# Kernel tuning notes

Hardware: AMD Instinct MI355X
Metric: run time of the kernel (lower is better)

The kernel has to match this reference:

```python
import jax, jax.numpy as jnp
from jax import lax

D_MODEL = 2048
BATCH = 1
SEQ = 16384
DEPTH = 4
DEC_BATCH = 32
DEC_SEQ = 64
PAST_LEN = 4096

CHUNK = 64
N_MIXERS = 3
N_A = (DEPTH + 2) // 3
N_B = (DEPTH + 1) // 3
N_C = DEPTH // 3
NORM_EPS = 1e-5
D_FF = 4 * D_MODEL

ATTN_HEADS = 32
ATTN_KV_HEADS = 4
ATTN_GROUP = ATTN_HEADS // ATTN_KV_HEADS
HEAD_DIM = D_MODEL // ATTN_HEADS
WINDOW = 128
WINDOW_CHUNKS = WINDOW // CHUNK
ROT_DIM = HEAD_DIM // 4
ROPE_THETA = 500000.0
QKV_DIM = (ATTN_HEADS + 2 * ATTN_KV_HEADS) * HEAD_DIM

RET_HEADS = 8
RET_DK = D_MODEL // RET_HEADS
RET_DV = 2 * RET_DK
RET_THETA = 10000.0
RET_GN_EPS = 1e-5
RET_IN_DIM = 2 * RET_HEADS * RET_DK + 2 * RET_HEADS * RET_DV

RWKV_HS = 64
RWKV_HEADS = D_MODEL // RWKV_HS
DECAY_LORA = 96
AAA_LORA = 96
GATE_LORA = 256
RWKV_GN_EPS = 64e-5


f32 = jnp.float32


def rmsnorm(x, g):
    xf = x.astype(f32)
    y = xf * lax.rsqrt(jnp.mean(xf * xf, axis=-1, keepdims=True) + NORM_EPS)
    return (y * g).astype(x.dtype)


def rope(x, pos, rot_dim, theta):
    half = rot_dim // 2
    inv = theta ** (-jnp.arange(half, dtype=f32) / half)
    ang = pos.astype(f32)[:, None] * inv[None, :]
    cos = jnp.cos(ang)[:, None, :]
    sin = jnp.sin(ang)[:, None, :]
    xf = x.astype(f32)
    x1, x2 = xf[..., :half], xf[..., half:rot_dim]
    out = jnp.concatenate([x1 * cos - x2 * sin, x2 * cos + x1 * sin, xf[..., rot_dim:]], axis=-1)
    return out.astype(x.dtype)


def sq_relu_mlp(h, w_up, w_down):
    return jnp.square(jax.nn.relu(h @ w_up)) @ w_down


def attn_qkv(h, w_qkv, pos):
    B, T, _ = h.shape
    qkv = h @ w_qkv
    qd, kd = ATTN_HEADS * HEAD_DIM, ATTN_KV_HEADS * HEAD_DIM
    q = qkv[..., :qd].reshape(B, T, ATTN_HEADS, HEAD_DIM)
    k = qkv[..., qd:qd + kd].reshape(B, T, ATTN_KV_HEADS, HEAD_DIM)
    v = qkv[..., qd + kd:].reshape(B, T, ATTN_KV_HEADS, HEAD_DIM)
    return rope(q, pos, ROT_DIM, ROPE_THETA), rope(k, pos, ROT_DIM, ROPE_THETA), v


def sink_attend(q, k, v, sinks, mask):
    s = jnp.einsum('bnqkgd,bnskd->bnkgqs', q, k).astype(f32) * (HEAD_DIM ** -0.5)
    if mask is not None:
        s = jnp.where(mask, s, -jnp.inf)
    sink = jnp.broadcast_to(sinks.astype(f32).reshape(ATTN_KV_HEADS, ATTN_GROUP, 1, 1), s.shape[:-1] + (1,))
    p = jax.nn.softmax(jnp.concatenate([s, sink], axis=-1), axis=-1)[..., :-1]
    return jnp.einsum('bnkgqs,bnskd->bnqkgd', p.astype(v.dtype), v)


def attn_prompt(h, w_qkv, sinks, w_o):
    B, T, _ = h.shape
    nc = T // CHUNK
    q, k, v = attn_qkv(h, w_qkv, jnp.arange(T))
    qc = q.reshape(B, nc, CHUNK, ATTN_KV_HEADS, ATTN_GROUP, HEAD_DIM)

    def band(x):
        xp = jnp.concatenate([jnp.zeros((B, WINDOW, ATTN_KV_HEADS, HEAD_DIM), x.dtype), x], axis=1)
        xp = xp.reshape(B, nc + WINDOW_CHUNKS, CHUNK, ATTN_KV_HEADS, HEAD_DIM)
        return jnp.concatenate([xp[:, j:j + nc] for j in range(WINDOW_CHUNKS + 1)], axis=2)

    kb, vb = band(k), band(v)
    key_chunk = jnp.arange(nc)[:, None] + jnp.arange((WINDOW_CHUNKS + 1) * CHUNK)[None, :] // CHUNK - WINDOW_CHUNKS
    mask = (key_chunk >= 0)[None, :, None, None, None, :]
    o = sink_attend(qc, kb, vb, sinks, mask).reshape(B, T, ATTN_HEADS * HEAD_DIM)
    return o @ w_o, k[:, -WINDOW:], v[:, -WINDOW:]


def attn_sample(h, cache_k, cache_v, w_qkv, sinks, w_o):
    B, T, _ = h.shape
    q, k, v = attn_qkv(h, w_qkv, PAST_LEN + jnp.arange(T))
    k_all = jnp.concatenate([cache_k.astype(k.dtype), k], axis=1)
    v_all = jnp.concatenate([cache_v.astype(v.dtype), v], axis=1)
    qc = q.reshape(B, 1, T, ATTN_KV_HEADS, ATTN_GROUP, HEAD_DIM)
    o = sink_attend(qc, k_all[:, None], v_all[:, None], sinks, None).reshape(B, T, ATTN_HEADS * HEAD_DIM)
    return o @ w_o, k_all[:, -WINDOW:], v_all[:, -WINDOW:]


def ret_project(h, w_in, pos):
    B, T, _ = h.shape
    proj = h @ w_in
    qd, vd = RET_HEADS * RET_DK, RET_HEADS * RET_DV
    q = proj[..., :qd].reshape(B, T, RET_HEADS, RET_DK)
    k = proj[..., qd:2 * qd].reshape(B, T, RET_HEADS, RET_DK)
    v = proj[..., 2 * qd:2 * qd + vd].reshape(B, T, RET_HEADS, RET_DV)
    g = proj[..., 2 * qd + vd:]
    q = rope(q, pos, RET_DK, RET_THETA)
    k = rope(k, pos, RET_DK, RET_THETA) * (RET_DK ** -0.5)
    return q, k, v, g


def retention_chunk(S, q, k, v):
    L = q.shape[1]
    lg = jnp.log1p(-jnp.exp2(-5.0 - jnp.arange(RET_HEADS, dtype=f32)))
    idx = jnp.arange(L, dtype=f32)
    diff = idx[:, None] - idx[None, :]
    decay = jnp.where(diff >= 0, jnp.exp(lg[:, None, None] * jnp.maximum(diff, 0.0)[None]), 0.0)
    qf, kf, vf = q.astype(f32), k.astype(f32), v.astype(f32)
    scores = jnp.einsum('blhd,bmhd->bhlm', qf, kf) * decay[None]
    xi = jnp.exp(lg[None, :] * (idx + 1.0)[:, None])
    zeta = jnp.exp(lg[None, :] * (L - 1.0 - idx)[:, None])
    o = jnp.einsum('bhlm,bmhe->blhe', scores, vf) + jnp.einsum('blhd,bhde->blhe', qf * xi[None, :, :, None], S)
    S_new = jnp.exp(lg * L)[None, :, None, None] * S + jnp.einsum('blhd,blhe->bhde', kf * zeta[None, :, :, None], vf)
    return S_new, o


def ret_output(o, g, gn_w, w_o):
    B, T = o.shape[:2]
    mu = jnp.mean(o, axis=-1, keepdims=True)
    var = jnp.mean(jnp.square(o - mu), axis=-1, keepdims=True)
    on = ((o - mu) * lax.rsqrt(var + RET_GN_EPS)).reshape(B, T, RET_HEADS * RET_DV) * gn_w
    return (jax.nn.silu(g.astype(f32)) * on).astype(g.dtype) @ w_o


def retention_prompt(h, w_in, gn_w, w_o):
    B, T, _ = h.shape
    nc = T // CHUNK
    q, k, v, g = ret_project(h, w_in, jnp.arange(T))
    to_chunks = lambda x: jnp.moveaxis(x.reshape((B, nc, CHUNK) + x.shape[2:]), 1, 0)
    S0 = jnp.zeros((B, RET_HEADS, RET_DK, RET_DV), f32)
    S, o = lax.scan(lambda s, qkv: retention_chunk(s, *qkv), S0, (to_chunks(q), to_chunks(k), to_chunks(v)))
    o = jnp.moveaxis(o, 0, 1).reshape(B, T, RET_HEADS, RET_DV)
    return ret_output(o, g, gn_w, w_o), S.astype(h.dtype)


def retention_sample(h, S_prev, w_in, gn_w, w_o):
    T = h.shape[1]
    q, k, v, g = ret_project(h, w_in, PAST_LEN + jnp.arange(T))
    S, o = retention_chunk(S_prev.astype(f32), q, k, v)
    return ret_output(o, g, gn_w, w_o), S.astype(S_prev.dtype)


def rwkv_mix(h, shift_prev, S0, mu, w_rkv, w_o, w0, w1, w2, a0, a1, a2, g1, g2, k_k, k_a, r_k, ln_w, ln_b):
    B, T, D = h.shape
    x_prev = jnp.concatenate([shift_prev[:, None].astype(h.dtype), h[:, :-1]], axis=1)
    xx = x_prev - h
    lerp = lambda i: h + xx * mu[i]
    r = lerp(0) @ w_rkv[0]
    k = lerp(2) @ w_rkv[1]
    v = lerp(3) @ w_rkv[2]
    w_log = -jax.nn.softplus(-(w0 + jnp.tanh(lerp(1) @ w1) @ w2).astype(f32)) - 0.5
    a = jax.nn.sigmoid((a0 + (lerp(4) @ a1) @ a2).astype(f32))
    g = jax.nn.sigmoid(lerp(5) @ g1) @ g2
    heads = lambda x: x.astype(f32).reshape(B, T, RWKV_HEADS, RWKV_HS)
    per_head = lambda p: p.astype(f32).reshape(RWKV_HEADS, RWKV_HS)
    r, k, v, a = heads(r), heads(k), heads(v), heads(a)
    decay = jnp.exp(-jnp.exp(heads(w_log)))
    kk = k * per_head(k_k)
    kk = kk / jnp.maximum(jnp.sqrt(jnp.sum(kk * kk, axis=-1, keepdims=True)), 1e-12)
    k = k * (1.0 + (a - 1.0) * per_head(k_a))

    def step(S, inp):
        r_t, k_t, v_t, w_t, kk_t, a_t = inp
        S = (S * w_t[:, :, None, :]
             + jnp.einsum('bhvk,bhk->bhv', S, -kk_t)[..., None] * (kk_t * a_t)[:, :, None, :]
             + v_t[..., None] * k_t[:, :, None, :])
        return S, jnp.einsum('bhvk,bhk->bhv', S, r_t)

    xs = tuple(jnp.moveaxis(t, 1, 0) for t in (r, k, v, decay, kk, a))
    S, o = lax.scan(step, S0.astype(f32), xs)
    o = jnp.moveaxis(o, 0, 1)
    mu_o = jnp.mean(o, axis=-1, keepdims=True)
    var_o = jnp.mean(jnp.square(o - mu_o), axis=-1, keepdims=True)
    on = ((o - mu_o) * lax.rsqrt(var_o + RWKV_GN_EPS)).reshape(B, T, D) * ln_w + ln_b
    bonus = (jnp.sum(r * k * r_k.astype(f32), axis=-1, keepdims=True) * v).reshape(B, T, D)
    out = ((on + bonus) * g.astype(f32)).astype(h.dtype) @ w_o
    return out, h[:, -1], S.astype(S0.dtype)


def setup_inputs(seed: int = 0) -> dict:
    key = jax.random.key(seed)
    ks = iter(jax.random.split(key, 48))

    def nrm(shape, scale):
        return jax.random.normal(next(ks), shape, f32) * scale

    def gain(shape):
        return 1.0 + nrm(shape, 0.02)

    D = D_MODEL
    return {
        'x_prompt': nrm((BATCH, SEQ, D), 1.0),
        'x_sample': nrm((DEC_BATCH, DEC_SEQ, D), 1.0),
        'cache_attn_k': nrm((N_A, DEC_BATCH, WINDOW, ATTN_KV_HEADS, HEAD_DIM), 1.0),
        'cache_attn_v': nrm((N_A, DEC_BATCH, WINDOW, ATTN_KV_HEADS, HEAD_DIM), 1.0),
        'state_ret': nrm((N_B, DEC_BATCH, RET_HEADS, RET_DK, RET_DV), 1.0),
        'state_rwkv': nrm((N_C, DEC_BATCH, RWKV_HEADS, RWKV_HS, RWKV_HS), 0.2),
        'state_rwkv_shift': nrm((N_C, DEC_BATCH, D), 1.0),
        'norm_mix': gain((DEPTH, D)),
        'norm_mlp': gain((DEPTH, D)),
        'norm_final': gain((D,)),
        'attn_w_qkv': nrm((N_A, D, QKV_DIM), D ** -0.5),
        'attn_sinks': nrm((N_A, ATTN_HEADS), 1.0),
        'attn_w_o': nrm((N_A, ATTN_HEADS * HEAD_DIM, D), (ATTN_HEADS * HEAD_DIM) ** -0.5),
        'ret_w_in': nrm((N_B, D, RET_IN_DIM), D ** -0.5),
        'ret_gn_w': gain((N_B, RET_HEADS * RET_DV)),
        'ret_w_o': nrm((N_B, RET_HEADS * RET_DV, D), (RET_HEADS * RET_DV) ** -0.5),
        'rwkv_mu': jax.random.uniform(next(ks), (N_C, 6, D), f32),
        'rwkv_w_rkv': nrm((N_C, 3, D, D), D ** -0.5),
        'rwkv_w_o': nrm((N_C, D, D), D ** -0.5),
        'rwkv_w0': -2.0 + nrm((N_C, D), 0.5),
        'rwkv_w1': nrm((N_C, D, DECAY_LORA), D ** -0.5),
        'rwkv_w2': nrm((N_C, DECAY_LORA, D), 0.5 * DECAY_LORA ** -0.5),
        'rwkv_a0': nrm((N_C, D), 0.1),
# ... rest of the reference not shown
```

## Files before the change

kernel.hip:

```cpp
#include <hip/hip_runtime.h>
#include <cstdio>
#include <cstdint>

#ifndef MK_PER_PHASE
#define MK_PER_PHASE 0
#endif

#define GAS __attribute__((address_space(1)))
#define LAS __attribute__((address_space(3)))
#define DI __device__ __forceinline__
typedef unsigned short bf16_t;
typedef short bf16x8 __attribute__((ext_vector_type(8)));
typedef short s16x4 __attribute__((ext_vector_type(4)));
typedef float f32x2 __attribute__((ext_vector_type(2)));
typedef float f32x4 __attribute__((ext_vector_type(4)));
typedef float f32x16 __attribute__((ext_vector_type(16)));
typedef unsigned u32x2 __attribute__((ext_vector_type(2)));
typedef unsigned u32x4 __attribute__((ext_vector_type(4)));
typedef __bf16 bf16x2_t __attribute__((ext_vector_type(2)));
typedef GAS unsigned gu32;

DI unsigned pk2(float lo, float hi) { f32x2 v = {lo, hi}; bf16x2_t b = __builtin_convertvector(v, bf16x2_t); return __builtin_bit_cast(unsigned, b); }
DI float bf2f(unsigned short u) { return __builtin_bit_cast(float, (unsigned)u << 16); }
DI float bflo(unsigned u) { return __builtin_bit_cast(float, u << 16); }
// ... 29 lines not shown
constexpr int NCHP = SEQ / 64, NCH = M / 64;
constexpr int DFF = 8192;
constexpr int AH = 32, AKV = 4, AHD = 64, AQKV = 2560, AWIN = 128;
constexpr int RH = 8, RDK = 256, RDV = 512, RIN = 12288, RVD = RH * RDV;
constexpr int WH = 32, WN = 64;
constexpr float NORM_EPS = 1e-5f;

namespace pg8 {
#define PG8_LAS __attribute__((address_space(3)))
#define PG8_GAS __attribute__((address_space(1)))
constexpr int BM = 256, BK = 64, HALF = 128, HTB = HALF * BK * 2  , STAGE_BYTES = 8 * HTB, NXCD = 8, WGM = 8;
__host__ __device__ __forceinline__ int lds_byte(int r, int c) { const int st = (r >> 4) * 2 + (c >> 5), rr = r & 15, cc = c & 31, ob = rr * 64 + cc * 2; return st * 1024 + (ob ^ (((ob >> 9) & 1) << 5)); }
__host__ __device__ __forceinline__ void stage_rc(int b, int& R, int& C) { const int st = b / 1024, sb = b % 1024, swz = sb ^ (((sb >> 9) & 1) << 5); R = (st >> 1) * 16 + swz / 64; C = (st & 1) * 32 + (swz % 64) / 2; }
__host__ __device__ __forceinline__ int perm32(int rho) { const int n = rho >> 4, i = rho & 15; return 8 * (i >> 2) + 4 * n + (i & 3); }

struct Unit { int pm, pn, z, i, ks; };
struct Gemm { const bf16_t* A; const bf16_t* Bt; int M, N, K; size_t zA, zB; };
constexpr int SK_LDS_OFF = 163840 - 512 + 320 + 96;

struct Order {
    int nM, nN, nz, per, G, c; long tot;
    __device__ __forceinline__ void init(int M, int N, int nz_, int G_, int c_) { nM = M / BM; nN = N / BM; nz = nz_; per = nM * nN; G = G_; c = c_; tot = (long)per * nz; }
    __device__ __forceinline__ bool split_ok() const { const int rem = per % G; return nz == 1 && rem > 0 && rem * 4 == G; }
    __device__ __forceinline__ void init_full_rounds(int M, int N, int G_, int c_) { init(M, N, 1, G_, c_); if (split_ok()) tot = (long)(per / G) * G; }
    __device__ __forceinline__ void map(long L, Unit& u) const {
        u.z = (int)(L / per); int wgid = (int)(L % per);
        { const int q = per / NXCD, r = per % NXCD, xcd = wgid % NXCD, off = wgid / NXCD; wgid = (xcd < r ? xcd * (q + 1) : r * (q + 1) + (xcd - r) * q) + off; }
        const int nig = WGM * nN, gid = wgid / nig, fm = gid * WGM, gsz = (nM - fm) < WGM ? (nM - fm) : WGM;
        u.pm = fm + ((wgid % nig) % gsz); u.pn = (wgid % nig) / gsz;
    }
    __device__ __forceinline__ bool next(int i, Unit& u) const {
        const long L = (long)i * G + c; if (L >= tot) return false;
        u.i = i; u.ks = 0; map(L, u); return true;
    }
};
struct OrderSK {
    Order o; int G, c;
    __device__ __forceinline__ void init(int M, int N, int G_, int c_) { o.init(M, N, 1, G_, c_); G = G_; c = c_; }
    __device__ __forceinline__ bool next(int i, Unit& u) const {
        if (i != 0 || !o.split_ok()) return false;
        const int rem = G >> 2; u.i = o.per / G; u.ks = c / rem; o.map((long)u.i * G + c % rem, u); return true;
    }
};
template <class Epi, bool ALIGN_EPI = true, bool SP2 = true, bool SPLITK = false, class Ord = Order>
__device__ __forceinline__ void gemm_phase(PG8_LAS unsigned char* lds, const Gemm g, const Ord& S, const Epi& E, int wave_id) {
    const int wid = wave_id, lane = lane_now(), tid = wid * 64 + lane, wr = wid >> 2, wc = wid & 3, fr = lane & 15, fq = lane >> 4;
    const int K = g.K; int nt = SPLITK ? K / BK / 4 : K / BK;
    if constexpr (SPLITK) asm volatile("" : "+s"(nt));
    unsigned voffA[2], voffB[2];
#pragma unroll
    for (int i = 0; i < 2; ++i) { int R, C; stage_rc(tid * 16 + i * 8192, R, C); const int Rb = Epi::PERM ? ((R & ~31) + perm32(R & 31)) : R;
        voffA[i] = (unsigned)(R * K + C) * 2u; voffB[i] = (unsigned)(Rb * K + C) * 2u; }
    const size_t kstep = (size_t)(BK * 2);
    const size_t hstep = (size_t)HALF * K * 2;
    const size_t tstep = 2 * hstep;
    const unsigned ldsw = (unsigned)wid * 1024u;
    const int aoff = lds_byte(wr * 64 + fr, fq * 8), boff = lds_byte(wc * 32 + fr, fq * 8);
#define PG8_SA(b, h) (((b) * 2 + (h)) * HTB)
#define PG8_SB(b, h) ((4 + (b) * 2 + (h)) * HTB)
#define PG8_STAGE(bufoff, gbase, voff) do { _Pragma("unroll") for (int _i = 0; _i < 2; ++_i) \
        __builtin_amdgcn_global_load_lds((const unsigned*)((const char*)(gbase) + (voff)[_i]), (PG8_LAS unsigned*)(lds + (bufoff) + ldsw + _i * 8192), 16, 0, 0); } while (0)
#define PG8_LDA(dst, b, h) do { _Pragma("unroll") for (int m = 0; m < 4; ++m) _Pragma("unroll") for (int k = 0; k < 2; ++k) dst[m][k] = *(const PG8_LAS bf16x8*)(lds + PG8_SA(b, h) + aoff + m * 2048 + k * 1024); } while (0)
#define PG8_LDB(dst, b, h) do { _Pragma("unroll") for (int n = 0; n < 2; ++n) _Pragma("unroll") for (int k = 0; k < 2; ++k) dst[n][k] = *(const PG8_LAS bf16x8*)(lds + PG8_SB(b, h) + boff + n * 2048 + k * 1024); } while (0)
#define PG8_MMA(ai, bj, At, Bt) do { __builtin_amdgcn_s_setprio(1); _Pragma("unroll") for (int m = 0; m < 4; ++m) _Pragma("unroll") for (int n = 0; n < 2; ++n) _Pragma("unroll") for (int k = 0; k < 2; ++k) \
        acc[ai][bj][m][n] = __builtin_amdgcn_mfma_f32_16x16x32_bf16(Bt[n][k], At[m][k], acc[ai][bj][m][n], 0, 0, 0); __builtin_amdgcn_s_setprio(0); } while (0)
#define PG8_WAIT_V(n) asm volatile("s_waitcnt vmcnt(" #n ")" ::: "memory")
#define PG8_WAIT_L(n) asm volatile("s_waitcnt lgkmcnt(" #n ")" ::: "memory")
#define PG8_BAR __builtin_amdgcn_s_barrier()
#define PG8_SCHED __builtin_amdgcn_sched_barrier(0)
    Unit cur, nxt; int ui = 0;
    if (!S.next(0, cur)) return;
    f32x4 acc[2][2][4][2];
#pragma unroll
    for (int a = 0; a < 2; ++a)
#pragma unroll
        for (int b = 0; b < 2; ++b)
#pragma unroll
            for (int m = 0; m < 4; ++m)
#pragma unroll
                for (int n = 0; n < 2; ++n) acc[a][b][m][n] = (f32x4){0.f, 0.f, 0.f, 0.f};
    bf16x8 At[4][2], B0[2][2], B1[2][2];
#define PG8_KOFF(u) (SPLITK ? (size_t)(u).ks * (size_t)nt * kstep : (size_t)0)
    const char* cA = (const char*)g.A + (size_t)cur.z * g.zA + (size_t)cur.pm * tstep + PG8_KOFF(cur); const char* cB = (const char*)g.Bt + (size_t)cur.z * g.zB + (size_t)cur.pn * tstep + PG8_KOFF(cur);
    if constexpr (SP2) {
        PG8_STAGE(PG8_SB(0, 0), cB, voffB); PG8_STAGE(PG8_SB(0, 1), cB + hstep, voffB); PG8_STAGE(PG8_SA(0, 0), cA, voffA); PG8_STAGE(PG8_SA(0, 1), cA + hstep, voffA);
        if (wr == 1) PG8_BAR;
        PG8_WAIT_V(2); PG8_BAR;
        PG8_STAGE(PG8_SB(1, 0), cB + kstep, voffB); PG8_STAGE(PG8_SA(1, 0), cA + kstep, voffA); PG8_STAGE(PG8_SB(1, 1), cB + hstep + kstep, voffB);
        PG8_WAIT_V(6); PG8_BAR;
    } else {
        PG8_STAGE(PG8_SB(0, 0), cB, voffB); PG8_STAGE(PG8_SA(0, 0), cA, voffA); PG8_STAGE(PG8_SB(0, 1), cB + hstep, voffB); PG8_STAGE(PG8_SA(0, 1), cA + hstep, voffA);
        if (wr == 1) PG8_BAR;
        PG8_WAIT_V(4); PG8_BAR;
        PG8_STAGE(PG8_SB(1, 0), cB + kstep, voffB); PG8_STAGE(PG8_SA(1, 0), cA + kstep, voffA); PG8_STAGE(PG8_SB(1, 1), cB + hstep + kstep, voffB);
        PG8_WAIT_V(6); PG8_BAR;
    }
    for (;;) {
// ... 139 lines not shown
                sq += __shfl_xor(sq, 16); sq += __shfl_xor(sq, 32);
                if (fq == 0) SS[(size_t)row * 32 + u.pn * 4 + wc] = sq; }
    }
};
struct EpiSlab {
    static constexpr bool PERM = true;
    const LAS unsigned* skp; int slot;
    DI void operator()(const f32x4 (&acc)[2][2][4][2], const Unit& u, int wr, int wc, int fr, int fq) const {
        int tid2 = (wr * 4 + wc) * 64 + lane_now(); asm volatile("" : "+v"(tid2));
        const unsigned long long pb = ((unsigned long long)(unsigned)__builtin_amdgcn_readfirstlane((int)skp[1]) << 32) | (unsigned)__builtin_amdgcn_readfirstlane((int)skp[0]);
        GAS char* p = (GAS char*)pb + (size_t)slot * 262144; const unsigned voff = (unsigned)tid2 * 16u;
#pragma unroll
        for (int q = 0; q < 32; ++q) *(GAS f32x4*)(p + q * 8192 + voff) = acc[q >> 4][(q >> 3) & 1][(q >> 1) & 3][q & 1];
    }
};
DI void sk_reduce(unsigned char LAS* lds, float* slabs, unsigned* cnts, const Unit& u, int st, int ks, bf16_t* XB, float* SS, int wave_id) {
    const int lane = lane_now(), tid = wave_id * 64 + lane, wr = wave_id >> 2, wc = wave_id & 3, fr = lane & 15, fq = lane >> 4;
    if (tid == 0) {
        unsigned* cnt = cnts + st * 4;
        __builtin_amdgcn_fence(__ATOMIC_RELEASE, "agent"); asm volatile("s_waitcnt vmcnt(0)" ::: "memory");
        (void)__hip_atomic_fetch_add(cnt, 1u, __ATOMIC_RELAXED, __HIP_MEMORY_SCOPE_AGENT);
        unsigned sp = 0; while (__hip_atomic_load(cnt, __ATOMIC_RELAXED, __HIP_MEMORY_SCOPE_AGENT) < 4u && ++sp < (1u << 24)) __builtin_amdgcn_s_sleep(1);
        __builtin_amdgcn_fence(__ATOMIC_ACQUIRE, "agent"); asm volatile("s_waitcnt vmcnt(0)" ::: "memory");
    }
    __syncthreads();
    const GAS char* p = (const GAS char*)slabs + (size_t)st * (4 * 262144); const unsigned voff = (unsigned)tid * 16u;
    const int ai = ks >> 1, row0 = u.pm * BM + wr * 64 + fr + ai * HALF, col0 = u.pn * BM + wc * 32 + 8 * fq;
#pragma unroll
    for (int mm = 0; mm < 2; ++mm) { const int m = 2 * (ks & 1) + mm, row = row0 + m * 16; bf16_t* xp = XB + (size_t)row * DM + col0;
        f32x4 v[2][2][4]; u32x4 xv[2];
#pragma unroll
        for (int bj = 0; bj < 2; ++bj) { xv[bj] = *(const u32x4*)(xp + bj * HALF);
#pragma unroll
            for (int n = 0; n < 2; ++n)
#pragma unroll
                for (int sl = 0; sl < 4; ++sl) v[bj][n][sl] = *(const GAS f32x4*)(p + (size_t)sl * 262144 + (((ai * 2 + bj) * 4 + m) * 2 + n) * 8192 + voff); }
        float sq = 0.f;
#pragma unroll
        for (int bj = 0; bj < 2; ++bj) {
            f32x4 r0 = (f32x4){bflo(xv[bj].x), bfhi(xv[bj].x), bflo(xv[bj].y), bfhi(xv[bj].y)}, r1 = (f32x4){bflo(xv[bj].z), bfhi(xv[bj].z), bflo(xv[bj].w), bfhi(xv[bj].w)};
            r0 = r0 + (((v[bj][0][0] + v[bj][0][1]) + v[bj][0][2]) + v[bj][0][3]); r1 = r1 + (((v[bj][1][0] + v[bj][1][1]) + v[bj][1][2]) + v[bj][1][3]);
            u32x4 wv; wv.x = pk2(r0[0], r0[1]); wv.y = pk2(r0[2], r0[3]); wv.z = pk2(r1[0], r1[1]); wv.w = pk2(r1[2], r1[3]); *(u32x4*)(xp + bj * HALF) = wv;
            sq += (r0[0] * r0[0] + r0[1] * r0[1]) + (r0[2] * r0[2] + r0[3] * r0[3]) + (r1[0] * r1[0] + r1[1] * r1[1]) + (r1[2] * r1[2] + r1[3] * r1[3]); }
        sq += __shfl_xor(sq, 16); sq += __shfl_xor(sq, 32);
        if (fq == 0) SS[(size_t)row * 32 + u.pn * 4 + wc] = sq; }
}
DI int tok_pos(int row) { return row < MP ? row : PAST + (row & 63); }
DI void sincos_rev(int pos, float inv, float& c, float& s) {
    double r = (double)pos * (double)inv * 0.15915494309189535; r = r - __builtin_floor(r); const float f = (float)r;
    s = __builtin_amdgcn_sinf(f); c = __builtin_amdgcn_cosf(f);
}
// ... 147 lines not shown
            else XB_SPIN(xb_ld(&bar[XB_TOPGEN]) == tg, bar);
            __builtin_amdgcn_fence(__ATOMIC_ACQUIRE, "agent");
            xb_add(&bar[XB_XGEN(b.x)], 1u);
            asm volatile("s_waitcnt vmcnt(0)" ::: "memory");
        } else {
            XB_SPIN(xb_ld(&bar[XB_XGEN(b.x)]) == gen, bar);
            __builtin_amdgcn_fence(__ATOMIC_ACQUIRE, "agent");
            asm volatile("s_waitcnt vmcnt(0)" ::: "memory");
        }
    }
    __syncthreads();
}
struct WG { LAS unsigned char* lds; int tid, lane, wave, gw, ngw, G, bid; };

DI void convert_w(const WG& w, const float* W, int Kv, int Nv, bf16_t* WT, int Kp, int Np, const float* gain = nullptr, int b0 = 0, int nb = 0) {
    LAS float* T = (LAS float*)w.lds;
    const int nkt = Kp / 128, nnt = Np / 128, ntile = nkt * nnt; if (nb == 0) nb = w.G;
    if (w.bid < b0) return;
    for (int tile = w.bid - b0; tile < ntile; tile += nb) { const int k0 = (tile / nnt) * 128, n0 = (tile % nnt) * 128;
        int tid = w.tid; asm volatile("" : "+v"(tid)); const int lane = tid & 63;
        LDS_BARRIER();
#pragma unroll
        for (int i = 0; i < 8; ++i) { const int kk = 16 * w.wave + 2 * i + (lane >> 5), k = k0 + kk, n = n0 + 4 * (lane & 31);
            f32x4 v = (f32x4){0.f, 0.f, 0.f, 0.f}; if (k < Kv && n < Nv) { v = *(const f32x4*)(W + (size_t)k * Nv + n); if (gain) v = v * gain[k]; }
            LAS float* tp = T + kk * 129 + 4 * (lane & 31); tp[0] = v.x; tp[1] = v.y; tp[2] = v.z; tp[3] = v.w; }
        LDS_BARRIER();
#pragma unroll
        for (int i = 0; i < 4; ++i) { const int nn = 16 * w.wave + 4 * i + (lane >> 4), kj = 8 * (lane & 15); const LAS float* sp = T + kj * 129 + nn;
            u32x4 o; o.x = pk2(sp[0], sp[129]); o.y = pk2(sp[2 * 129], sp[3 * 129]); o.z = pk2(sp[4 * 129], sp[5 * 129]); o.w = pk2(sp[6 * 129], sp[7 * 129]);
            *(u32x4*)(WT + (size_t)(n0 + nn) * Kp + k0 + kj) = o; }
    }
}

DI void rows0(const WG& w, const float* xp, const float* xs, bf16_t* XB, float* SS) {
    for (int m = w.gw; m < M; m += w.ngw) {
        const float* xr = (m < MP) ? xp + (size_t)m * DM : xs + (size_t)(m - MP) * DM;
        f32x4 v[8]; float s = 0.f;
#pragma unroll
        for (int j = 0; j < 8; ++j) { v[j] = ((const f32x4*)xr)[w.lane + 64 * j]; s += (v[j].x * v[j].x + v[j].y * v[j].y) + (v[j].z * v[j].z + v[j].w * v[j].w); }
        s = wave_sum_fast(s); if (w.lane < 32) SS[(size_t)m * 32 + w.lane] = (w.lane == 0) ? s : 0.f;
#pragma unroll
        for (int j = 0; j < 8; ++j) { u32x2 o; o.x = pk2(v[j].x, v[j].y); o.y = pk2(v[j].z, v[j].w); ((u32x2*)(XB + (size_t)m * DM))[w.lane + 64 * j] = o; }
    }
}
DI float rs_of_row(const float* ps, int m, int lane) { const float v = (lane < 32) ? ps[(size_t)m * 32 + lane] : 0.f; return 1.f / sqrtf(wave_sum_fast(v) * (1.f / DM) + NORM_EPS); }
DI void norm_rows(const WG& w, const float* xp, const float* xs, const float* gain, bf16_t* H, float* shp, float* shs) {
// ... 808 lines not shown
    const float* norm_mix = args.in[7];
    int ph = 0;
#if MK_PER_PHASE
#define SEAM() do { } while (0)
#else
#define SEAM() xcd_barrier(bar, w.wave)
#endif
#define PH_BEGIN if (ph >= lo && ph < hi) { { const int l_ = lane_now(); w.lane = l_; w.tid = w.wave * 64 + l_; }
#define PH_END   if (ph + 1 < hi) SEAM(); } ++ph;
#define GEMM_LDS ((PG8_LAS unsigned char*)w.lds)
#define SSQ(s) (SS + (size_t)(s) * M * 32)
#define RSTAB ((const LAS float*)(w.lds + pg8::RSTAB_OFF))
#define SK_SLAB ((float*)(BIG + 300 * MiB))
#define SK_CNT ((unsigned*)(ctl + CW_SPLIT + (size_t)(ph * 16 + (args.dup & 15)) * 256))
#define SK_SETUP if (w.tid == 0) { volatile LAS unsigned long long* skp_ = (volatile LAS unsigned long long*)(w.lds + pg8::SK_LDS_OFF); skp_[0] = (unsigned long long)SK_SLAB; }
#define GEMM_RESID_SK(Aexpr, Wexpr, Kdim, ssq_) { pg8::Gemm g{Aexpr, Wexpr, M, DM, Kdim, 0, 0}; pg8::Order S; S.init_full_rounds(M, DM, w.G, w.bid); pg8::EpiResid E{nullptr, nullptr, XBO, ssq_}; pg8::gemm_phase<pg8::EpiResid>(GEMM_LDS, g, S, E, w.wave); \
        pg8::OrderSK S2; S2.init(M, DM, w.G, w.bid); pg8::Unit u2; if (S2.next(0, u2)) { SK_SETUP const int st_ = w.bid % (w.G >> 2), ks_ = w.bid / (w.G >> 2); pg8::EpiSlab E2{(const LAS unsigned*)(w.lds + pg8::SK_LDS_OFF), st_ * 4 + ks_}; \
            pg8::gemm_phase<pg8::EpiSlab, true, true, true, pg8::OrderSK>(GEMM_LDS, g, S2, E2, w.wave); pg8::sk_reduce(w.lds, SK_SLAB, SK_CNT, u2, st_, ks_, XBO, ssq_, w.wave); } }
#define TAIL_B0 64
#define MLP_PHASES(s_in, tail_stmt) \
    PH_BEGIN { pg8::Gemm g{XB, WUP, M, DFF, DM, 0, 0}; pg8::Order S; S.init(M, DFF, 1, w.G, w.bid); pg8::fill_rs_table(w.lds, S, SSQ(s_in), w.tid); pg8::EpiRelu2 E{(bf16_t*)BIG, DFF, RSTAB}; pg8::gemm_phase<pg8::EpiRelu2>(GEMM_LDS, g, S, E, w.wave); } PH_END \
    PH_BEGIN { GEMM_RESID_SK((bf16_t*)BIG, WDN, DFF, SSQ((s_in) + 1) + ssd) tail_stmt } PH_END
#define ATTN_PHASES(j, resP_, resS_, s_in, tail_stmt) { \
    bf16_t* Qb = (bf16_t*)BIG; bf16_t* Kb = (bf16_t*)(BIG + 72 * MiB); bf16_t* Vb = (bf16_t*)(BIG + 81 * MiB); bf16_t* AO = (bf16_t*)(BIG + 90 * MiB); \
    const float* ck = args.in[2] + (size_t)(j) * 1048576; const float* cv = args.in[3] + (size_t)(j) * 1048576; \
    float* kS = args.out + O_KS + (size_t)(j) * 1048576; float* vS = args.out + O_VS + (size_t)(j) * 1048576; \
    PH_BEGIN { pg8::Gemm g{XB, (bf16_t*)WMIX, M, AQKV, DM, 0, 0}; pg8::Order S; S.init(M, AQKV, 1, w.G, w.bid); pg8::fill_rs_table(w.lds, S, SSQ(s_in), w.tid); pg8::EpiAttnQKV E{Qb, args.out, O_KP + (size_t)(j) * 32768, O_KS + (size_t)(j) * 1048576, RSTAB}; pg8::gemm_phase<pg8::EpiAttnQKV>(GEMM_LDS, g, S, E, w.wave); } PH_END \
    PH_BEGIN attn_phase(w, Qb, Kb, Vb, ck, cv, args.in[11] + (j) * AH, AO); cache_shift(w, ck, cv, kS, vS); PH_END \
    PH_BEGIN { pg8::Gemm g{AO, (bf16_t*)(WMIX + 10 * MiB), M, DM, DM, 0, 0}; pg8::Order S; S.init(M, DM, 1, w.G, w.bid); pg8::EpiResid E{resP_, resS_, XBO, SSQ((s_in) + 1) + ssd}; pg8::gemm_phase<pg8::EpiResid>(GEMM_LDS, g, S, E, w.wave); tail_stmt } PH_END }

    PH_BEGIN rows0(w, args.in[0], args.in[1], XB, SSQ(0)); attn_convert(w, args, 0, 0, 0, 0); up_convert(w, args, 0, 0, 0); PH_END
    ATTN_PHASES(0, args.in[0], args.in[1], 0, dn_convert(w, args, 0, TAIL_B0, w.G - TAIL_B0);)
    MLP_PHASES(1, ret_convert(w, args, TAIL_B0, w.G - TAIL_B0); up_convert(w, args, 1, TAIL_B0, w.G - TAIL_B0);)
    {
        bf16_t* P = (bf16_t*)BIG; bf16_t* RO = (bf16_t*)(BIG + 432 * MiB);
        PH_BEGIN { pg8::Gemm g{XB, (bf16_t*)WMIX, M, RIN, DM, 0, 0}; pg8::Order S; S.init(M, RIN, 1, w.G, w.bid); pg8::fill_rs_table(w.lds, S, SSQ(2), w.tid); pg8::EpiRetProj E{P, RSTAB}; pg8::gemm_phase<pg8::EpiRetProj>(GEMM_LDS, g, S, E, w.wave); } PH_END
        bf16_t* slots = (bf16_t*)(BIG + 576 * MiB);
        PH_BEGIN ret_chain_phase<0>(w, P, RO, args.in[4], slots, args.out + O_RS, 0); PH_END
        PH_BEGIN ret_prefix_phase(w, slots, args.out + O_RP); PH_END
        PH_BEGIN ret_chain_phase<1>(w, P, RO, args.in[4], slots, args.out + O_RS, args.dup); PH_END
        PH_BEGIN ret_gn_phase(w, P, RO, args.in[14], args.dup ? (bf16_t*)(BIG + 576 * MiB) : RO); PH_END
        PH_BEGIN { GEMM_RESID_SK(RO, (bf16_t*)(WMIX + 48 * MiB), RVD, SSQ(3) + ssd) dn_convert(w, args, 1, TAIL_B0, w.G - TAIL_B0); } PH_END
    }
    MLP_PHASES(3, rwkv_convert(w, args, TAIL_B0, w.G - TAIL_B0); up_convert(w, args, 2, TAIL_B0, w.G - TAIL_B0);)
    {
        bf16_t* XL = (bf16_t*)BIG; bf16_t* Rb = (bf16_t*)(BIG + 432 * MiB); bf16_t* L1 = (bf16_t*)(BIG + 648 * MiB);
        float* LW = (float*)BIG; bf16_t* Ab = (bf16_t*)(BIG + 144 * MiB); bf16_t* Gb = (bf16_t*)(BIG + 216 * MiB);
        unsigned char* seg0 = BIG + 288 * MiB; unsigned char* seg1 = BIG + 345 * MiB; float* bonus = (float*)(BIG + 402 * MiB); unsigned char* sbuf = BIG + 648 * MiB;
        bf16_t* Ob = (bf16_t*)(BIG + 705 * MiB);
        RwkvIn rin{Rb, Rb + (size_t)M * DM, Rb + (size_t)2 * M * DM, Ab, Gb, LW, args.in[27], args.in[28], args.in[29], args.in[30], args.in[31], bonus, Ob};
        PH_BEGIN lerp_rows(w, XB, SSQ(4), norm_mix + 2 * DM, args.in[6], args.in[16], XL, args.out + O_SHP, args.out + O_SHS); PH_END
        PH_BEGIN { { pg8::Gemm g{XL, (bf16_t*)WMIX, M, DM, DM, U72, 8 * MiB}; pg8::Order S; S.init(M, DM, 3, w.G, w.bid); pg8::EpiAct E{Rb, DM, (size_t)M * DM, 0, (const LAS float*)nullptr}; pg8::gemm_phase<pg8::EpiAct>(GEMM_LDS, g, S, E, w.wave); }
                   { pg8::Gemm g{XL + (size_t)3 * M * DM, (bf16_t*)(WMIX + 32 * MiB), M, 256, DM, U72, 1 * MiB}; pg8::Order S; S.init(M, 256, 3, w.G, w.bid); pg8::EpiAct E{L1, 256, (size_t)M * 256, 2 | (0 << 4) | (3 << 8), (const LAS float*)nullptr}; pg8::gemm_phase<pg8::EpiAct>(GEMM_LDS, g, S, E, w.wave); } } PH_END
        PH_BEGIN { int k2 = 256; asm volatile("" : "+s"(k2));     pg8::Gemm g{L1, (bf16_t*)(WMIX + 35 * MiB), M, DM, k2, (size_t)M * 256 * 2, 1 * MiB}; pg8::Order S; S.init(M, DM, 3, w.G, w.bid); pg8::EpiRwkv2 E{LW, Ab, args.in[19], args.in[22]}; pg8::gemm_phase<pg8::EpiRwkv2>(GEMM_LDS, g, S, E, w.wave); } PH_END
#pragma unroll 1
        for (int k = 0; k < 9; ++k) { PH_BEGIN rwkv_phi(w, rin, k, seg0, seg1, sbuf, args.in[5], args.out + O_WP, args.out + O_WS, args.dup, ctl + CW_QUEUE + 64 * (k + 16 * (args.dup & 15)), MISC + 16); PH_END }
        PH_BEGIN rwkv_final_phase<false>(w, rin, args.dup ? (bf16_t*)(BIG + 576 * MiB) : Ob, w.gw, w.ngw); PH_END
        PH_BEGIN { pg8::Gemm g{Ob, (bf16_t*)(WMIX + 24 * MiB), M, DM, DM, 0, 0}; pg8::Order S; S.init(M, DM, 1, w.G, w.bid); pg8::EpiResid E{nullptr, nullptr, XBO, SSQ(5) + ssd}; pg8::gemm_phase<pg8::EpiResid>(GEMM_LDS, g, S, E, w.wave); dn_convert(w, args, 2, TAIL_B0, w.G - TAIL_B0); } PH_END
    }
    MLP_PHASES(5, attn_convert(w, args, 1, 3, TAIL_B0, w.G - TAIL_B0); up_convert(w, args, 3, TAIL_B0, w.G - TAIL_B0);)
    ATTN_PHASES(1, (const float*)nullptr, (const float*)nullptr, 6, dn_convert(w, args, 3, TAIL_B0, w.G - TAIL_B0);)
    PH_BEGIN { pg8::Gemm g{XB, WUP, M, DFF, DM, 0, 0}; pg8::Order S; S.init(M, DFF, 1, w.G, w.bid); pg8::fill_rs_table(w.lds, S, SSQ(7), w.tid); pg8::EpiRelu2 E{(bf16_t*)BIG, DFF, RSTAB}; pg8::gemm_phase<pg8::EpiRelu2>(GEMM_LDS, g, S, E, w.wave); } PH_END
    PH_BEGIN { GEMM_RESID_SK((bf16_t*)BIG, WDN, DFF, SSQ(8) + ssd) } PH_END
    PH_BEGIN final_norm(w, XB, SSQ(8), args.in[9], args.out); PH_END
}

extern "C" void kernel_launch(void* const* d_in, const int* in_sizes, int n_in, void* d_out, int out_size, void* d_ws, size_t ws_size, hipStream_t stream) {
    static int grid = 0;
    if (grid == 0) {
        if (n_in != 34 || (size_t)out_size != O_END || ws_size < WS_END) { fprintf(stderr, "kernel_launch: unexpected shapes: n_in %d out %d ws %zu (need %zu)\n", n_in, out_size, ws_size, (size_t)WS_END); grid = -1; return; }
        int dev = 0, cus = 0;
        if (hipGetDevice(&dev) != hipSuccess || hipDeviceGetAttribute(&cus, hipDeviceAttributeMultiprocessorCount, dev) != hipSuccess) { grid = -1; return; }
        if (hipFuncSetAttribute((const void*)fwd_kernel, hipFuncAttributeMaxDynamicSharedMemorySize, LDS_BYTES) != hipSuccess) { fprintf(stderr, "kernel_launch: hipFuncSetAttribute failed\n"); grid = -1; return; }
        int per_cu = 0;
        if (hipOccupancyMaxActiveBlocksPerMultiprocessor(&per_cu, (const void*)fwd_kernel, 512, LDS_BYTES) != hipSuccess || per_cu < 1) { fprintf(stderr, "kernel_launch: occupancy query reports %d\n", per_cu); }
        (void)hipGetLastError();
        grid = cus;
    }
// ... 14 lines not shown
```

Before: 9.113 ms.

## Use 3-way split-K in mid-layer tails and prefetch weight conversion

The split-K tail of the residual GEMMs now takes a configurable number of K slices. Most mid-layer phases use three slices, which frees a quarter of the workgroups (ids 192 and up) to start the weight-conversion work earlier. The weight-conversion routine is restructured to keep three tiles of loads in flight in registers and to double-buffer the LDS transpose, which hides global-load latency. It also adds debug flags in args.dup to disable split-K and the tail work, at the cost of more register pressure and more per-slice K work.

```diff
diff --git a/kernel.hip b/kernel.hip
--- a/kernel.hip
+++ b/kernel.hip
@@ -67,7 +67,7 @@
 __host__ __device__ __forceinline__ void stage_rc(int b, int& R, int& C) { const int st = b / 1024, sb = b % 1024, swz = sb ^ (((sb >> 9) & 1) << 5); R = (st >> 1) * 16 + swz / 64; C = (st & 1) * 32 + (swz % 64) / 2; }
 __host__ __device__ __forceinline__ int perm32(int rho) { const int n = rho >> 4, i = rho & 15; return 8 * (i >> 2) + 4 * n + (i & 3); }
 
-struct Unit { int pm, pn, z, i, ks; };
+struct Unit { int pm, pn, z, i, ks, k0, nk; };
 struct Gemm { const bf16_t* A; const bf16_t* Bt; int M, N, K; size_t zA, zB; };
 constexpr int SK_LDS_OFF = 163840 - 512 + 320 + 96;
 
@@ -88,18 +88,20 @@
     }
 };
 struct OrderSK {
-    Order o; int G, c;
-    __device__ __forceinline__ void init(int M, int N, int G_, int c_) { o.init(M, N, 1, G_, c_); G = G_; c = c_; }
-    __device__ __forceinline__ bool next(int i, Unit& u) const {
-        if (i != 0 || !o.split_ok()) return false;
-        const int rem = G >> 2; u.i = o.per / G; u.ks = c / rem; o.map((long)u.i * G + c % rem, u); return true;
-    }
+    Order o; int G, c, nsl;
+    __device__ __forceinline__ void init(int M, int N, int G_, int c_, int nsl_) { o.init(M, N, 1, G_, c_); G = G_; c = c_; nsl = nsl_; }
+    __device__ __forceinline__ bool next(int i, Unit& u, int nt_all) const {
+        const int rem = G >> 2;
+        if (i != 0 || !o.split_ok() || c >= rem * nsl) return false;
+        u.i = o.per / G; u.ks = c / rem; o.map((long)u.i * G + c % rem, u);
+        const int it = nt_all >> 1, b0 = (it * u.ks + nsl - 1) / nsl, b1 = (it * (u.ks + 1) + nsl - 1) / nsl; u.k0 = 2 * b0; u.nk = 2 * (b1 - b0); return true;
+    }
+    __device__ __forceinline__ bool next(int i, Unit& u) const { return false; }
 };
 template <class Epi, bool ALIGN_EPI = true, bool SP2 = true, bool SPLITK = false, class Ord = Order>
 __device__ __forceinline__ void gemm_phase(PG8_LAS unsigned char* lds, const Gemm g, const Ord& S, const Epi& E, int wave_id) {
     const int wid = wave_id, lane = lane_now(), tid = wid * 64 + lane, wr = wid >> 2, wc = wid & 3, fr = lane & 15, fq = lane >> 4;
-    const int K = g.K; int nt = SPLITK ? K / BK / 4 : K / BK;
-    if constexpr (SPLITK) asm volatile("" : "+s"(nt));
+    const int K = g.K; int nt = K / BK;
     unsigned voffA[2], voffB[2];
 #pragma unroll
     for (int i = 0; i < 2; ++i) { int R, C; stage_rc(tid * 16 + i * 8192, R, C); const int Rb = Epi::PERM ? ((R & ~31) + perm32(R & 31)) : R;
@@ -122,7 +124,8 @@
 #define PG8_BAR __builtin_amdgcn_s_barrier()
 #define PG8_SCHED __builtin_amdgcn_sched_barrier(0)
     Unit cur, nxt; int ui = 0;
-    if (!S.next(0, cur)) return;
+    if constexpr (SPLITK) { if (!S.next(0, cur, nt)) return; nt = cur.nk; asm volatile("" : "+s"(nt)); }
+    else { if (!S.next(0, cur)) return; }
     f32x4 acc[2][2][4][2];
 #pragma unroll
     for (int a = 0; a < 2; ++a)
@@ -133,7 +136,7 @@
 #pragma unroll
                 for (int n = 0; n < 2; ++n) acc[a][b][m][n] = (f32x4){0.f, 0.f, 0.f, 0.f};
     bf16x8 At[4][2], B0[2][2], B1[2][2];
-#define PG8_KOFF(u) (SPLITK ? (size_t)(u).ks * (size_t)nt * kstep : (size_t)0)
+#define PG8_KOFF(u) (SPLITK ? (size_t)(u).k0 * kstep : (size_t)0)
     const char* cA = (const char*)g.A + (size_t)cur.z * g.zA + (size_t)cur.pm * tstep + PG8_KOFF(cur); const char* cB = (const char*)g.Bt + (size_t)cur.z * g.zB + (size_t)cur.pn * tstep + PG8_KOFF(cur);
     if constexpr (SP2) {
         PG8_STAGE(PG8_SB(0, 0), cB, voffB); PG8_STAGE(PG8_SB(0, 1), cB + hstep, voffB); PG8_STAGE(PG8_SA(0, 0), cA, voffA); PG8_STAGE(PG8_SA(0, 1), cA + hstep, voffA);
@@ -303,27 +306,27 @@
         for (int q = 0; q < 32; ++q) *(GAS f32x4*)(p + q * 8192 + voff) = acc[q >> 4][(q >> 3) & 1][(q >> 1) & 3][q & 1];
     }
 };
-DI void sk_reduce(unsigned char LAS* lds, float* slabs, unsigned* cnts, const Unit& u, int st, int ks, bf16_t* XB, float* SS, int wave_id) {
+DI void sk_reduce(unsigned char LAS* lds, float* slabs, unsigned* cnts, const Unit& u, int st, int ks, int nsl, bf16_t* XB, float* SS, int wave_id) {
     const int lane = lane_now(), tid = wave_id * 64 + lane, wr = wave_id >> 2, wc = wave_id & 3, fr = lane & 15, fq = lane >> 4;
     if (tid == 0) {
         unsigned* cnt = cnts + st * 4;
         __builtin_amdgcn_fence(__ATOMIC_RELEASE, "agent"); asm volatile("s_waitcnt vmcnt(0)" ::: "memory");
         (void)__hip_atomic_fetch_add(cnt, 1u, __ATOMIC_RELAXED, __HIP_MEMORY_SCOPE_AGENT);
-        unsigned sp = 0; while (__hip_atomic_load(cnt, __ATOMIC_RELAXED, __HIP_MEMORY_SCOPE_AGENT) < 4u && ++sp < (1u << 24)) __builtin_amdgcn_s_sleep(1);
+        unsigned sp = 0; while (__hip_atomic_load(cnt, __ATOMIC_RELAXED, __HIP_MEMORY_SCOPE_AGENT) < (unsigned)nsl && ++sp < (1u << 24)) __builtin_amdgcn_s_sleep(1);
         __builtin_amdgcn_fence(__ATOMIC_ACQUIRE, "agent"); asm volatile("s_waitcnt vmcnt(0)" ::: "memory");
     }
     __syncthreads();
     const GAS char* p = (const GAS char*)slabs + (size_t)st * (4 * 262144); const unsigned voff = (unsigned)tid * 16u;
-    const int ai = ks >> 1, row0 = u.pm * BM + wr * 64 + fr + ai * HALF, col0 = u.pn * BM + wc * 32 + 8 * fq;
-#pragma unroll
-    for (int mm = 0; mm < 2; ++mm) { const int m = 2 * (ks & 1) + mm, row = row0 + m * 16; bf16_t* xp = XB + (size_t)row * DM + col0;
+    const int rowb = u.pm * BM + wr * 64 + fr, col0 = u.pn * BM + wc * 32 + 8 * fq;
+#pragma unroll 1
+    for (int cm = ks; cm < 8; cm += nsl) { const int ai = cm >> 2, m = cm & 3, row = rowb + ai * HALF + m * 16; bf16_t* xp = XB + (size_t)row * DM + col0;
         f32x4 v[2][2][4]; u32x4 xv[2];
 #pragma unroll
         for (int bj = 0; bj < 2; ++bj) { xv[bj] = *(const u32x4*)(xp + bj * HALF);
 #pragma unroll
             for (int n = 0; n < 2; ++n)
 #pragma unroll
-                for (int sl = 0; sl < 4; ++sl) v[bj][n][sl] = *(const GAS f32x4*)(p + (size_t)sl * 262144 + (((ai * 2 + bj) * 4 + m) * 2 + n) * 8192 + voff); }
+                for (int sl = 0; sl < 4; ++sl) v[bj][n][sl] = (sl < nsl) ? *(const GAS f32x4*)(p + (size_t)sl * 262144 + (((ai * 2 + bj) * 4 + m) * 2 + n) * 8192 + voff) : (f32x4){0.f, 0.f, 0.f, 0.f}; }
         float sq = 0.f;
 #pragma unroll
         for (int bj = 0; bj < 2; ++bj) {
@@ -501,22 +504,34 @@
 struct WG { LAS unsigned char* lds; int tid, lane, wave, gw, ngw, G, bid; };
 
 DI void convert_w(const WG& w, const float* W, int Kv, int Nv, bf16_t* WT, int Kp, int Np, const float* gain = nullptr, int b0 = 0, int nb = 0) {
-    LAS float* T = (LAS float*)w.lds;
     const int nkt = Kp / 128, nnt = Np / 128, ntile = nkt * nnt; if (nb == 0) nb = w.G;
     if (w.bid < b0) return;
-    for (int tile = w.bid - b0; tile < ntile; tile += nb) { const int k0 = (tile / nnt) * 128, n0 = (tile % nnt) * 128;
-        int tid = w.tid; asm volatile("" : "+v"(tid)); const int lane = tid & 63;
-        LDS_BARRIER();
-#pragma unroll
-        for (int i = 0; i < 8; ++i) { const int kk = 16 * w.wave + 2 * i + (lane >> 5), k = k0 + kk, n = n0 + 4 * (lane & 31);
-            f32x4 v = (f32x4){0.f, 0.f, 0.f, 0.f}; if (k < Kv && n < Nv) { v = *(const f32x4*)(W + (size_t)k * Nv + n); if (gain) v = v * gain[k]; }
-            LAS float* tp = T + kk * 129 + 4 * (lane & 31); tp[0] = v.x; tp[1] = v.y; tp[2] = v.z; tp[3] = v.w; }
-        LDS_BARRIER();
-#pragma unroll
-        for (int i = 0; i < 4; ++i) { const int nn = 16 * w.wave + 4 * i + (lane >> 4), kj = 8 * (lane & 15); const LAS float* sp = T + kj * 129 + nn;
-            u32x4 o; o.x = pk2(sp[0], sp[129]); o.y = pk2(sp[2 * 129], sp[3 * 129]); o.z = pk2(sp[4 * 129], sp[5 * 129]); o.w = pk2(sp[6 * 129], sp[7 * 129]);
-            *(u32x4*)(WT + (size_t)(n0 + nn) * Kp + k0 + kj) = o; }
-    }
+    int tile = w.bid - b0; if (tile >= ntile) return;
+    int tid = w.tid; asm volatile("" : "+v"(tid)); const int lane = tid & 63, wv = tid >> 6;
+    f32x4 r0[8], r1[8], r2[8], r3[8]; float g0[8], g1[8], g2[8], g3[8]; int it = 0;
+#define CW_LOAD(dst, gd, tl) { const int k0_ = ((tl) / nnt) * 128, n0_ = ((tl) % nnt) * 128; _Pragma("unroll") for (int i = 0; i < 8; ++i) { const int k = k0_ + 16 * wv + 2 * i + (lane >> 5), n = n0_ + 4 * (lane & 31); \
+        f32x4 x_ = (f32x4){0.f, 0.f, 0.f, 0.f}; float g_ = 1.f; if (k < Kv && n < Nv) { x_ = *(const f32x4*)(W + (size_t)k * Nv + n); if (gain) g_ = gain[k]; } dst[i] = x_; gd[i] = g_; } }
+#define CW_STEP(cur, gc, pf, gp) { const int k0 = (tile / nnt) * 128, n0 = (tile % nnt) * 128; LAS float* T = (LAS float*)w.lds + (it & 1) * (128 * 129 + 64); const int tp_ = tile + 3 * nb; \
+        if (tp_ < ntile) CW_LOAD(pf, gp, tp_) \
+        _Pragma("unroll") for (int i = 0; i < 8; ++i) { const int kk = 16 * wv + 2 * i + (lane >> 5); LAS float* tp = T + kk * 129 + 4 * (lane & 31); tp[0] = cur[i].x * gc[i]; tp[1] = cur[i].y * gc[i]; tp[2] = cur[i].z * gc[i]; tp[3] = cur[i].w * gc[i]; } \
+        LDS_BARRIER(); \
+        _Pragma("unroll") for (int i = 0; i < 4; ++i) { const int nn = 16 * wv + 4 * i + (lane >> 4), kj = 8 * (lane & 15); const LAS float* sp = T + kj * 129 + nn; \
+            u32x4 o; o.x = pk2(sp[0], sp[129]); o.y = pk2(sp[2 * 129], sp[3 * 129]); o.z = pk2(sp[4 * 129], sp[5 * 129]); o.w = pk2(sp[6 * 129], sp[7 * 129]); \
+            *(u32x4*)(WT + (size_t)(n0 + nn) * Kp + k0 + kj) = o; } \
+        ++it; tile += nb; }
+    CW_LOAD(r0, g0, tile)
+    if (tile + nb < ntile) CW_LOAD(r1, g1, tile + nb)
+    if (tile + 2 * nb < ntile) CW_LOAD(r2, g2, tile + 2 * nb)
+    LDS_BARRIER();
+    for (;;) {
+        CW_STEP(r0, g0, r3, g3) if (tile >= ntile) break;
+        CW_STEP(r1, g1, r0, g0) if (tile >= ntile) break;
+        CW_STEP(r2, g2, r1, g1) if (tile >= ntile) break;
+        CW_STEP(r3, g3, r2, g2) if (tile >= ntile) break;
+    }
+#undef CW_LOAD
+#undef CW_STEP
+    LDS_BARRIER();
 }
 
 DI void rows0(const WG& w, const float* xp, const float* xs, bf16_t* XB, float* SS) {
@@ -1355,13 +1370,14 @@
 #define SK_SLAB ((float*)(BIG + 300 * MiB))
 #define SK_CNT ((unsigned*)(ctl + CW_SPLIT + (size_t)(ph * 16 + (args.dup & 15)) * 256))
 #define SK_SETUP if (w.tid == 0) { volatile LAS unsigned long long* skp_ = (volatile LAS unsigned long long*)(w.lds + pg8::SK_LDS_OFF); skp_[0] = (unsigned long long)SK_SLAB; }
-#define GEMM_RESID_SK(Aexpr, Wexpr, Kdim, ssq_) { pg8::Gemm g{Aexpr, Wexpr, M, DM, Kdim, 0, 0}; pg8::Order S; S.init_full_rounds(M, DM, w.G, w.bid); pg8::EpiResid E{nullptr, nullptr, XBO, ssq_}; pg8::gemm_phase<pg8::EpiResid>(GEMM_LDS, g, S, E, w.wave); \
-        pg8::OrderSK S2; S2.init(M, DM, w.G, w.bid); pg8::Unit u2; if (S2.next(0, u2)) { SK_SETUP const int st_ = w.bid % (w.G >> 2), ks_ = w.bid / (w.G >> 2); pg8::EpiSlab E2{(const LAS unsigned*)(w.lds + pg8::SK_LDS_OFF), st_ * 4 + ks_}; \
-            pg8::gemm_phase<pg8::EpiSlab, true, true, true, pg8::OrderSK>(GEMM_LDS, g, S2, E2, w.wave); pg8::sk_reduce(w.lds, SK_SLAB, SK_CNT, u2, st_, ks_, XBO, ssq_, w.wave); } }
+#define GEMM_RESID_SK(Aexpr, Wexpr, Kdim, ssq_, nsl_) { pg8::Gemm g{Aexpr, Wexpr, M, DM, Kdim, 0, 0}; pg8::Order S; S.init_full_rounds(M, DM, w.G, w.bid); pg8::EpiResid E{nullptr, nullptr, XBO, ssq_}; pg8::gemm_phase<pg8::EpiResid>(GEMM_LDS, g, S, E, w.wave); \
+        pg8::OrderSK S2; S2.init(M, DM, w.G, w.bid, nsl_); pg8::Unit u2; if (!(args.dup & 32) && S2.next(0, u2, (Kdim) / 64)) { SK_SETUP const int st_ = w.bid % (w.G >> 2), ks_ = w.bid / (w.G >> 2); pg8::EpiSlab E2{(const LAS unsigned*)(w.lds + pg8::SK_LDS_OFF), st_ * 4 + ks_}; \
+            pg8::gemm_phase<pg8::EpiSlab, true, true, true, pg8::OrderSK>(GEMM_LDS, g, S2, E2, w.wave); pg8::sk_reduce(w.lds, SK_SLAB, SK_CNT, u2, st_, ks_, nsl_, XBO, ssq_, w.wave); } }
+#define TAIL_SK 192
 #define TAIL_B0 64
-#define MLP_PHASES(s_in, tail_stmt) \
+#define MLP_PHASES(s_in, nsl_, tail_stmt) \
     PH_BEGIN { pg8::Gemm g{XB, WUP, M, DFF, DM, 0, 0}; pg8::Order S; S.init(M, DFF, 1, w.G, w.bid); pg8::fill_rs_table(w.lds, S, SSQ(s_in), w.tid); pg8::EpiRelu2 E{(bf16_t*)BIG, DFF, RSTAB}; pg8::gemm_phase<pg8::EpiRelu2>(GEMM_LDS, g, S, E, w.wave); } PH_END \
-    PH_BEGIN { GEMM_RESID_SK((bf16_t*)BIG, WDN, DFF, SSQ((s_in) + 1) + ssd) tail_stmt } PH_END
+    PH_BEGIN { GEMM_RESID_SK((bf16_t*)BIG, WDN, DFF, SSQ((s_in) + 1) + ssd, nsl_) if (!(args.dup & 16)) { tail_stmt } } PH_END
 #define ATTN_PHASES(j, resP_, resS_, s_in, tail_stmt) { \
     bf16_t* Qb = (bf16_t*)BIG; bf16_t* Kb = (bf16_t*)(BIG + 72 * MiB); bf16_t* Vb = (bf16_t*)(BIG + 81 * MiB); bf16_t* AO = (bf16_t*)(BIG + 90 * MiB); \
     const float* ck = args.in[2] + (size_t)(j) * 1048576; const float* cv = args.in[3] + (size_t)(j) * 1048576; \
@@ -1372,7 +1388,7 @@
 
     PH_BEGIN rows0(w, args.in[0], args.in[1], XB, SSQ(0)); attn_convert(w, args, 0, 0, 0, 0); up_convert(w, args, 0, 0, 0); PH_END
     ATTN_PHASES(0, args.in[0], args.in[1], 0, dn_convert(w, args, 0, TAIL_B0, w.G - TAIL_B0);)
-    MLP_PHASES(1, ret_convert(w, args, TAIL_B0, w.G - TAIL_B0); up_convert(w, args, 1, TAIL_B0, w.G - TAIL_B0);)
+    MLP_PHASES(1, 3, ret_convert(w, args, TAIL_SK, w.G - TAIL_SK); up_convert(w, args, 1, TAIL_SK, w.G - TAIL_SK);)
     {
         bf16_t* P = (bf16_t*)BIG; bf16_t* RO = (bf16_t*)(BIG + 432 * MiB);
         PH_BEGIN { pg8::Gemm g{XB, (bf16_t*)WMIX, M, RIN, DM, 0, 0}; pg8::Order S; S.init(M, RIN, 1, w.G, w.bid); pg8::fill_rs_table(w.lds, S, SSQ(2), w.tid); pg8::EpiRetProj E{P, RSTAB}; pg8::gemm_phase<pg8::EpiRetProj>(GEMM_LDS, g, S, E, w.wave); } PH_END
@@ -1381,9 +1397,9 @@
         PH_BEGIN ret_prefix_phase(w, slots, args.out + O_RP); PH_END
         PH_BEGIN ret_chain_phase<1>(w, P, RO, args.in[4], slots, args.out + O_RS, args.dup); PH_END
         PH_BEGIN ret_gn_phase(w, P, RO, args.in[14], args.dup ? (bf16_t*)(BIG + 576 * MiB) : RO); PH_END
-        PH_BEGIN { GEMM_RESID_SK(RO, (bf16_t*)(WMIX + 48 * MiB), RVD, SSQ(3) + ssd) dn_convert(w, args, 1, TAIL_B0, w.G - TAIL_B0); } PH_END
-    }
-    MLP_PHASES(3, rwkv_convert(w, args, TAIL_B0, w.G - TAIL_B0); up_convert(w, args, 2, TAIL_B0, w.G - TAIL_B0);)
+        PH_BEGIN { GEMM_RESID_SK(RO, (bf16_t*)(WMIX + 48 * MiB), RVD, SSQ(3) + ssd, 3) dn_convert(w, args, 1, TAIL_SK, w.G - TAIL_SK); } PH_END
+    }
+    MLP_PHASES(3, 3, rwkv_convert(w, args, TAIL_SK, w.G - TAIL_SK); up_convert(w, args, 2, TAIL_SK, w.G - TAIL_SK);)
     {
         bf16_t* XL = (bf16_t*)BIG; bf16_t* Rb = (bf16_t*)(BIG + 432 * MiB); bf16_t* L1 = (bf16_t*)(BIG + 648 * MiB);
         float* LW = (float*)BIG; bf16_t* Ab = (bf16_t*)(BIG + 144 * MiB); bf16_t* Gb = (bf16_t*)(BIG + 216 * MiB);
@@ -1399,10 +1415,10 @@
         PH_BEGIN rwkv_final_phase<false>(w, rin, args.dup ? (bf16_t*)(BIG + 576 * MiB) : Ob, w.gw, w.ngw); PH_END
         PH_BEGIN { pg8::Gemm g{Ob, (bf16_t*)(WMIX + 24 * MiB), M, DM, DM, 0, 0}; pg8::Order S; S.init(M, DM, 1, w.G, w.bid); pg8::EpiResid E{nullptr, nullptr, XBO, SSQ(5) + ssd}; pg8::gemm_phase<pg8::EpiResid>(GEMM_LDS, g, S, E, w.wave); dn_convert(w, args, 2, TAIL_B0, w.G - TAIL_B0); } PH_END
     }
-    MLP_PHASES(5, attn_convert(w, args, 1, 3, TAIL_B0, w.G - TAIL_B0); up_convert(w, args, 3, TAIL_B0, w.G - TAIL_B0);)
+    MLP_PHASES(5, 3, attn_convert(w, args, 1, 3, TAIL_SK, w.G - TAIL_SK); up_convert(w, args, 3, TAIL_SK, w.G - TAIL_SK);)
     ATTN_PHASES(1, (const float*)nullptr, (const float*)nullptr, 6, dn_convert(w, args, 3, TAIL_B0, w.G - TAIL_B0);)
     PH_BEGIN { pg8::Gemm g{XB, WUP, M, DFF, DM, 0, 0}; pg8::Order S; S.init(M, DFF, 1, w.G, w.bid); pg8::fill_rs_table(w.lds, S, SSQ(7), w.tid); pg8::EpiRelu2 E{(bf16_t*)BIG, DFF, RSTAB}; pg8::gemm_phase<pg8::EpiRelu2>(GEMM_LDS, g, S, E, w.wave); } PH_END
-    PH_BEGIN { GEMM_RESID_SK((bf16_t*)BIG, WDN, DFF, SSQ(8) + ssd) } PH_END
+    PH_BEGIN { GEMM_RESID_SK((bf16_t*)BIG, WDN, DFF, SSQ(8) + ssd, 4) } PH_END
     PH_BEGIN final_norm(w, XB, SSQ(8), args.in[9], args.out); PH_END
 }
 
```

New measurement: 8.926 ms. 1.02x faster.
